# Kernel tuning notes

Measured on AMD Instinct MI355X. Metric: run time of the kernel, lower is better.

## Reference

```python
"""One layer of a bidirectional hybrid encoder trunk.

Layer = three sandwich-normed sub-layers on the residual stream x:
  1. parallel token-mixer block (Griffin-style gated merge):
       h = RMSNorm(x); ONE combined projection h @ w_in gives q/k/v for the
       dilated sliding-window attention heads (3 head groups, LongNet mixture of
       dilations), q/k/v for the differential-attention heads, and two
       D_MODEL-wide gate pre-activations. Each branch output is projected to
       D_MODEL, merged by per-channel sigmoid gates, then one output projection,
       post-RMSNorm, residual add.
  2. cross-attention (4 heads) into 256 memory tokens, sandwich-normed.
  3. squared-ReLU MLP (4*D_MODEL hidden), sandwich-normed.
Inputs : x (BATCH, SEQ, D_MODEL) f32, mem (BATCH, 256, D_MODEL) f32,
         positions (BATCH, SEQ) int32, plus per-layer weights (leading DEPTH axis).
Output : (BATCH, SEQ, D_MODEL).
"""
import jax, jax.numpy as jnp
from jax import lax
import numpy as np

D_MODEL = 4096
BATCH = 2
SEQ = 4096
DEPTH = 1

HEAD_DIM = 128
DIL_CONFIGS = ((128, 1), (512, 4), (2048, 16))
N_DIL_GROUPS = 3
DIL_HEADS = 8
DIL_WIDTH = N_DIL_GROUPS * DIL_HEADS * HEAD_DIM
DIL_OUT_WIDTH = DIL_HEADS * HEAD_DIM
DIFF_HEADS = 8
DIFF_QK_WIDTH = DIFF_HEADS * 2 * HEAD_DIM
DIFF_V_DIM = 2 * HEAD_DIM
DIFF_V_WIDTH = DIFF_HEADS * DIFF_V_DIM
MEM_LEN = 256
MEM_HEADS = 4
MEM_WIDTH = MEM_HEADS * HEAD_DIM
D_FF = 4 * D_MODEL
ROPE_THETA = 10000.0
Q_BLOCK = 128
NORM_EPS = 1e-6
MASK_VALUE = -1e30
IN_SPLITS = (DIL_WIDTH, DIL_WIDTH, DIL_WIDTH,
             DIFF_QK_WIDTH, DIFF_QK_WIDTH, DIFF_V_WIDTH,
             D_MODEL, D_MODEL)
D_IN = DIL_WIDTH * 3 + DIFF_QK_WIDTH * 2 + DIFF_V_WIDTH + 2 * D_MODEL


def _split_points():
    pts, acc = [], 0
    for s in IN_SPLITS[:-1]:
        acc += s
        pts.append(acc)
    return pts


def rms_norm(x, g):
    xf = x.astype(jnp.float32)
    y = xf * lax.rsqrt(jnp.mean(xf * xf, axis=-1, keepdims=True) + NORM_EPS)
    return (y * g.astype(jnp.float32)).astype(x.dtype)


def rope(x, positions):
    """Rotary embedding over the full last dim. x: (B, S, ..., D); positions: (B, S)."""
    d = x.shape[-1]
    inv_freq = ROPE_THETA ** (-jnp.arange(0, d, 2, dtype=jnp.float32) / d)
    ang = positions.astype(jnp.float32)[..., None] * inv_freq
    ang = ang.reshape(ang.shape[:2] + (1,) * (x.ndim - 3) + (d // 2,))
    cos, sin = jnp.cos(ang), jnp.sin(ang)
    xf = x.astype(jnp.float32)
    x1, x2 = xf[..., : d // 2], xf[..., d // 2:]
    out = jnp.concatenate([x1 * cos - x2 * sin, x2 * cos + x1 * sin], axis=-1)
    return out.astype(x.dtype)


def dilated_attention(q, k, v):
    """Bidirectional dilated sliding-window attention, LongNet mixture of dilations.
    q, k, v: (B, S, G, H, D). Group g attends, for each query i, to keys
    i + j*dil_g for |j*dil_g| <= window_g/2 (gathered by stride). Group outputs
    for head slot h are merged with weights proportional to their softmax
    denominators (softmax over the groups' log-sum-exp). Returns (B, S, H*D)."""
    b, s, g_n, h_n, d = q.shape
    nb = s // Q_BLOCK
    scale = HEAD_DIM ** -0.5
    q_blocks = q.reshape(b, nb, Q_BLOCK, g_n, h_n, d).transpose(1, 0, 2, 3, 4, 5)

    def one_block(args):
        q_blk, blk = args
        qpos = blk * Q_BLOCK + jnp.arange(Q_BLOCK)
        outs, lses = [], []
        for g, (window, dil) in enumerate(DIL_CONFIGS):
            n_side = window // (2 * dil)
            offsets = jnp.arange(-n_side, n_side + 1) * dil
            idx = qpos[:, None] + offsets[None, :]
            valid = (idx >= 0) & (idx < s)
            idx = jnp.clip(idx, 0, s - 1)
            k_sel = k[:, :, g][:, idx]
            v_sel = v[:, :, g][:, idx]
            sc = jnp.einsum('bqhd,bqjhd->bhqj', q_blk[:, :, g], k_sel,
                            preferred_element_type=jnp.float32) * scale
            sc = jnp.where(valid[None, None], sc, MASK_VALUE)
            m = jnp.max(sc, axis=-1, keepdims=True)
            p = jnp.exp(sc - m)
            l = jnp.sum(p, axis=-1, keepdims=True)
            o = jnp.einsum('bhqj,bqjhd->bqhd', p, v_sel.astype(jnp.float32))
            o = o / l.transpose(0, 2, 1, 3)
            outs.append(o)
            lses.append((m + jnp.log(l))[..., 0].transpose(0, 2, 1))
        o_all = jnp.stack(outs, axis=0)
        alpha = jax.nn.softmax(jnp.stack(lses, axis=0), axis=0)[..., None]
        return jnp.sum(alpha * o_all, axis=0).astype(q.dtype)

    out = lax.map(one_block, (q_blocks, jnp.arange(nb)))
    return out.transpose(1, 0, 2, 3, 4).reshape(b, s, h_n * d)


def differential_attention(q, k, v, lam, lam_init, subln):
    """Bidirectional differential attention (Diff Transformer).
    q, k: (B, S, H, 2, D); v: (B, S, H, 2D). attn = softmax(q1 k1) - lam * softmax(q2 k2);
    per-head RMSNorm, scaled by (1 - lam_init). Swept over 128-query blocks.
    Returns (B, S, H*2D)."""
    b, s, h_n, _, d = q.shape
    nb = s // Q_BLOCK
    scale = HEAD_DIM ** -0.5
    q_blocks = q.reshape(b, nb, Q_BLOCK, h_n, 2, d).transpose(1, 0, 2, 3, 4, 5)
    v32 = v.astype(jnp.float32)

    def one_block(q_blk):
        sc = jnp.einsum('bqhcd,bkhcd->bchqk', q_blk, k,
                        preferred_element_type=jnp.float32) * scale
        a = jax.nn.softmax(sc, axis=-1)
        attn = a[:, 0] - lam * a[:, 1]
        o = jnp.einsum('bhqk,bkhe->bqhe', attn, v32)
        o = rms_norm(o, subln) * (1.0 - lam_init)
        return o.astype(q.dtype)

    out = lax.map(one_block, q_blocks)
    return out.transpose(1, 0, 2, 3, 4).reshape(b, s, h_n * DIFF_V_DIM)


def memory_cross_attention(h, m, w_q, w_kv, w_o):
    b, s, _ = h.shape
    q = (h @ w_q).reshape(b, s, MEM_HEADS, HEAD_DIM)
    kv = m @ w_kv
    k, v = jnp.split(kv, 2, axis=-1)
    k = k.reshape(b, m.shape[1], MEM_HEADS, HEAD_DIM)
    v = v.reshape(b, m.shape[1], MEM_HEADS, HEAD_DIM)
    sc = jnp.einsum('bshd,bmhd->bhsm', q, k,
                    preferred_element_type=jnp.float32) * HEAD_DIM ** -0.5
    a = jax.nn.softmax(sc, axis=-1)
    o = jnp.einsum('bhsm,bmhd->bshd', a, v.astype(jnp.float32)).astype(h.dtype)
    return o.reshape(b, s, MEM_WIDTH) @ w_o


def setup_inputs(seed: int = 0) -> dict:
    key = jax.random.key(seed)
    ks = jax.random.split(key, 24)
    f32 = jnp.float32

    def dense(k, fan_in, fan_out):
        return jax.random.normal(k, (DEPTH, fan_in, fan_out), f32) * fan_in ** -0.5

    def gain(k, n):
        return 1.0 + 0.05 * jax.random.normal(k, (DEPTH, n), f32)

    return {
        "x": jax.random.normal(ks[0], (BATCH, SEQ, D_MODEL), f32),
        "mem": jax.random.normal(ks[1], (BATCH, MEM_LEN, D_MODEL), f32),
        "positions": (jnp.arange(SEQ, dtype=jnp.int32)[None, :]
                      + jax.random.randint(ks[2], (BATCH, 1), 0, 1024, dtype=jnp.int32)),
        "norm_mix_pre": gain(ks[3], D_MODEL),
        "w_in": dense(ks[4], D_MODEL, D_IN),
        "w_a": dense(ks[5], DIL_OUT_WIDTH, D_MODEL),
        "w_b": dense(ks[6], DIFF_V_WIDTH, D_MODEL),
        "w_mix_out": dense(ks[7], D_MODEL, D_MODEL),
        "norm_mix_post": gain(ks[8], D_MODEL),
        "lambda_q1": 0.1 * jax.random.normal(ks[9], (DEPTH, HEAD_DIM), f32),
        "lambda_k1": 0.1 * jax.random.normal(ks[10], (DEPTH, HEAD_DIM), f32),
        "lambda_q2": 0.1 * jax.random.normal(ks[11], (DEPTH, HEAD_DIM), f32),
        "lambda_k2": 0.1 * jax.random.normal(ks[12], (DEPTH, HEAD_DIM), f32),
        "diff_subln": gain(ks[13], DIFF_V_DIM),
        "norm_mem_pre": gain(ks[14], D_MODEL),
        "norm_mem_kv": gain(ks[15], D_MODEL),
        "w_mem_q": dense(ks[16], D_MODEL, MEM_WIDTH),
        "w_mem_kv": dense(ks[17], D_MODEL, 2 * MEM_WIDTH),
        "w_mem_o": dense(ks[18], MEM_WIDTH, D_MODEL),
        "norm_mem_post": gain(ks[19], D_MODEL),
        "norm_mlp_pre": gain(ks[20], D_MODEL),
        "w_mlp_up": dense(ks[21], D_MODEL, D_FF),
        "w_mlp_down": dense(ks[22], D_FF, D_MODEL),
        "norm_mlp_post": gain(ks[23], D_MODEL),
    }


def reference(x, mem, positions, norm_mix_pre, w_in, w_a, w_b, w_mix_out, norm_mix_post,
              lambda_q1, lambda_k1, lambda_q2, lambda_k2, diff_subln,
              norm_mem_pre, norm_mem_kv, w_mem_q, w_mem_kv, w_mem_o, norm_mem_post,
              norm_mlp_pre, w_mlp_up, w_mlp_down, norm_mlp_post):
    b, s, _ = x.shape
    for layer in range(DEPTH):
        h = rms_norm(x, norm_mix_pre[layer])
        proj = h @ w_in[layer]
        qa, ka, va, qb, kb, vb, ga, gb = jnp.split(proj, _split_points(), axis=-1)

        qa = rope(qa.reshape(b, s, N_DIL_GROUPS, DIL_HEADS, HEAD_DIM), positions)
        ka = rope(ka.reshape(b, s, N_DIL_GROUPS, DIL_HEADS, HEAD_DIM), positions)
        va = va.reshape(b, s, N_DIL_GROUPS, DIL_HEADS, HEAD_DIM)
        out_a = dilated_attention(qa, ka, va)

        qb = rope(qb.reshape(b, s, DIFF_HEADS, 2, HEAD_DIM), positions)
        kb = rope(kb.reshape(b, s, DIFF_HEADS, 2, HEAD_DIM), positions)
        vb = vb.reshape(b, s, DIFF_HEADS, DIFF_V_DIM)
        lam_init = 0.8 - 0.6 * float(np.exp(-0.3 * layer))
        lam = (jnp.exp(jnp.sum(lambda_q1[layer].astype(jnp.float32) * lambda_k1[layer].astype(jnp.float32)))
               - jnp.exp(jnp.sum(lambda_q2[layer].astype(jnp.float32) * lambda_k2[layer].astype(jnp.float32)))
               + lam_init)
        out_b = differential_attention(qb, kb, vb, lam, lam_init, diff_subln[layer])

        merged = (jax.nn.sigmoid(ga) * (out_a @ w_a[layer])
                  + jax.nn.sigmoid(gb) * (out_b @ w_b[layer]))
        x = x + rms_norm(merged @ w_mix_out[layer], norm_mix_post[layer])

        h = rms_norm(x, norm_mem_pre[layer])
        m = rms_norm(mem, norm_mem_kv[layer])
        y = memory_cross_attention(h, m, w_mem_q[layer], w_mem_kv[layer], w_mem_o[layer])
        x = x + rms_norm(y, norm_mem_post[layer])

        h = rms_norm(x, norm_mlp_pre[layer])
        u = jnp.square(jax.nn.relu(h @ w_mlp_up[layer]))
        x = x + rms_norm(u @ w_mlp_down[layer], norm_mlp_post[layer])
    return x
```

## Files before the change

### kernel.hip

```cpp
#include <hip/hip_runtime.h>
#include <cstdio>
#include <cstdint>

constexpr int DM = 4096, BATCH = 2, SEQ = 4096, MTOK = BATCH * SEQ;
constexpr int HD = 128;
constexpr int DIL_W = 3072, DIFF_QK = 2048, DIFF_V = 2048;
constexpr int C_QA = 0, C_KA = 3072, C_VA = 6144, C_QB = 9216, C_KB = 11264, C_VB = 13312, C_GA = 15360, C_GB = 19456, D_IN = 23552;
constexpr int MEM_LEN = 256, MROWS = BATCH * MEM_LEN, MEM_W = 512, D_FF = 16384;
constexpr float NORM_EPS = 1e-6f;
constexpr float ATT_SCALE = 0.088388347648318440f;

constexpr size_t MiB = 1u << 20;
constexpr size_t WS_CTL = 0, CTL_ZERO_BYTES = 1 * MiB;
constexpr size_t WS_ROPE = 2 * MiB;
constexpr size_t WS_SA = 6 * MiB;
constexpr size_t WS_SB = 6 * MiB + 64 * 1024;
constexpr size_t WS_SU = 6 * MiB + 128 * 1024;
constexpr size_t WS_SD = 6 * MiB + 160 * 1024, WS_WSUM = 6 * MiB + 176 * 1024;
constexpr size_t WS_SA0 = 6 * MiB + 192 * 1024, WS_SBIN = 6 * MiB + 256 * 1024;
constexpr size_t WS_SA4 = 6 * MiB + 384 * 1024, WS_SA5 = 6 * MiB + 416 * 1024, WS_SBA = 6 * MiB + 448 * 1024, WS_SBB = 6 * MiB + 464 * 1024;
constexpr int CW_UMAX = 65536;
constexpr size_t WS_WIN = 8 * MiB;
constexpr size_t WS_W8 = WS_WIN + 48 * MiB;
constexpr size_t WS_H8 = WS_WIN + 116 * MiB;
constexpr size_t WS_WA = WS_WIN + 184 * MiB;
constexpr size_t WS_WB = WS_WA + 8 * MiB;
constexpr size_t WS_WMIX = WS_WB + 16 * MiB;
constexpr size_t WS_WMQ = WS_WMIX + 32 * MiB;
constexpr size_t WS_WMKV = WS_WMQ + 4 * MiB;
constexpr size_t WS_WMO = WS_WMKV + 8 * MiB;
constexpr size_t WS_WUP = WS_WMO + 4 * MiB;
constexpr size_t WS_WDN = WS_WUP + 128 * MiB;
constexpr size_t WS_H = WS_WDN + 128 * MiB;
constexpr size_t WS_MB = WS_H + 64 * MiB;
constexpr size_t WS_PROJ = WS_MB + 4 * MiB;
constexpr size_t WS_U = WS_PROJ;
constexpr size_t WS_OD = WS_PROJ + 368 * MiB;
constexpr size_t WS_LSE = WS_OD + 96 * MiB;
constexpr size_t WS_OBR = WS_LSE + 1 * MiB;
constexpr size_t WS_DTMP = WS_OBR + 64 * MiB;
constexpr size_t WS_OA = WS_DTMP + 32 * MiB;
constexpr size_t WS_OBN = WS_OA + 16 * MiB;
constexpr size_t WS_MERGED = WS_OBN + 32 * MiB;
constexpr size_t WS_Y = WS_MERGED + 64 * MiB;
constexpr size_t WS_Q2 = WS_Y + 128 * MiB;
constexpr size_t WS_KV2 = WS_Q2 + 8 * MiB;
constexpr size_t WS_O2 = WS_KV2 + 1 * MiB;
constexpr size_t WS_END = WS_O2 + 8 * MiB;
constexpr int CW_TMO = 0, CW_CODE = 1, CW_BAR = 4096;

constexpr int RING_OFF = 0, RING_BYTES = 131072;
constexpr int LDSCTL_OFF = 133120, MISC_OFF = LDSCTL_OFF + 320;
constexpr int LDS_BYTES = 147456;
// ... 201 lines not shown
                    f32x4 v1 = __builtin_convertvector(__builtin_bit_cast(i32x4, acc[ai][bj][m][1]), f32x4) * (sbv[bj][1] * sr);
#pragma unroll
                    for (int j = 0; j < 4; ++j) { const float a = fmaxf(v0[j], 0.f), b = fmaxf(v1[j], 0.f); v0[j] = a * a; v1[j] = b * b; }
                    u32x4 w; w.x = cvt_pk_bf16(v0[0], v0[1]); w.y = cvt_pk_bf16(v0[2], v0[3]); w.z = cvt_pk_bf16(v1[0], v1[1]); w.w = cvt_pk_bf16(v1[2], v1[3]);
                    *(u32x4*)(rowp + bj * HALF) = w;
#pragma unroll
                    for (int j = 0; j < 4; ++j) { const unsigned wj = w[j]; rp = __builtin_elementwise_max(rp, __builtin_bit_cast(u16x2, wj)); } }
                unsigned rmx = (unsigned)(rp.x > rp.y ? rp.x : rp.y) << 16;
                { const unsigned a = (unsigned)__shfl_xor((int)rmx, 16); rmx = rmx > a ? rmx : a; const unsigned b = (unsigned)__shfl_xor((int)rmx, 32); rmx = rmx > b ? rmx : b; }
                if (fq == 0) atomicMax(umax + r, rmx); }
    }
};
struct EpiI8Down {
    static constexpr bool PERM = true, AFTER_DRAIN = false, ROPEMAP = false;
    bf16_t* O; int ldc; const float* sa; const float* sb; const int* wsum;
    __device__ __forceinline__ void operator()(const f32x4 (&acc)[2][2][4][2], const Unit& u, int wr, int wc, int fr, int fq) const {
        const int row0 = u.pm * BM + wr * 64 + fr, col0 = u.pn * BM + wc * 32 + 8 * fq;
        f32x4 sbv[2][2], off[2][2];
#pragma unroll
        for (int bj = 0; bj < 2; ++bj)
#pragma unroll
            for (int n = 0; n < 2; ++n) { sbv[bj][n] = *(const f32x4*)(sb + col0 + bj * HALF + 4 * n); off[bj][n] = __builtin_convertvector(*(const i32x4*)(wsum + col0 + bj * HALF + 4 * n), f32x4) * 128.f; }
        float srv[8];
#pragma unroll
        for (int i = 0; i < 8; ++i) srv[i] = sa[(size_t)(row0 + (i >> 2) * HALF + (i & 3) * 16)];
#pragma unroll
        for (int ai = 0; ai < 2; ++ai)
#pragma unroll
            for (int m = 0; m < 4; ++m) { const size_t r = (size_t)(row0 + ai * HALF + m * 16); const float sr = srv[ai * 4 + m]; bf16_t* rowp = O + r * ldc + col0;
#pragma unroll
                for (int bj = 0; bj < 2; ++bj) {
                    const f32x4 v0 = (__builtin_convertvector(__builtin_bit_cast(i32x4, acc[ai][bj][m][0]), f32x4) + off[bj][0]) * (sbv[bj][0] * sr);
                    const f32x4 v1 = (__builtin_convertvector(__builtin_bit_cast(i32x4, acc[ai][bj][m][1]), f32x4) + off[bj][1]) * (sbv[bj][1] * sr);
                    u32x4 w; w.x = cvt_pk_bf16(v0[0], v0[1]); w.y = cvt_pk_bf16(v0[2], v0[3]); w.z = cvt_pk_bf16(v1[0], v1[1]); w.w = cvt_pk_bf16(v1[2], v1[3]);
                    *(u32x4*)(rowp + bj * HALF) = w; } }
    }
};
__device__ __forceinline__ float bfl(unsigned w) { return __builtin_bit_cast(float, w << 16); }
__device__ __forceinline__ float bfh(unsigned w) { return __builtin_bit_cast(float, w & 0xffff0000u); }
template <bool ADD> struct EpiGate {
    static constexpr bool PERM = true, AFTER_DRAIN = false, ROPEMAP = false;
    bf16_t* O; int ldc; const bf16_t* gate; int ldg;
    __device__ __forceinline__ void operator()(const f32x4 (&acc)[2][2][4][2], const Unit& u, int wr, int wc, int fr, int fq) const {
        const int row0 = u.pm * BM + wr * 64 + fr, col0 = u.pn * BM + wc * 32 + 8 * fq;
#pragma unroll
        for (int am = 0; am < 4; ++am) { const int ai = am >> 1;
            u32x4 gv[4][2], pv[4][2];
#pragma unroll
            for (int m = 2 * (am & 1); m < 2 * (am & 1) + 2; ++m) { const size_t r = (size_t)(row0 + ai * HALF + m * 16);
#pragma unroll
                for (int bj = 0; bj < 2; ++bj) { gv[m][bj] = *(const u32x4*)(gate + r * ldg + col0 + bj * HALF); if (ADD) pv[m][bj] = *(const u32x4*)(O + r * ldc + col0 + bj * HALF); } }
#pragma unroll
            for (int m = 2 * (am & 1); m < 2 * (am & 1) + 2; ++m) { const size_t r = (size_t)(row0 + ai * HALF + m * 16); bf16_t* rowp = O + r * ldc + col0;
#pragma unroll
                for (int bj = 0; bj < 2; ++bj) { f32x4 v0 = acc[ai][bj][m][0], v1 = acc[ai][bj][m][1];
                    const u32x4 g = gv[m][bj];
                    v0[0] *= bfl(g.x); v0[1] *= bfh(g.x); v0[2] *= bfl(g.y); v0[3] *= bfh(g.y); v1[0] *= bfl(g.z); v1[1] *= bfh(g.z); v1[2] *= bfl(g.w); v1[3] *= bfh(g.w);
                    if (ADD) { const u32x4 p = pv[m][bj];
                        v0[0] += bfl(p.x); v0[1] += bfh(p.x); v0[2] += bfl(p.y); v0[3] += bfh(p.y); v1[0] += bfl(p.z); v1[1] += bfh(p.z); v1[2] += bfl(p.w); v1[3] += bfh(p.w); }
                    u32x4 w; w.x = cvt_pk_bf16(v0[0], v0[1]); w.y = cvt_pk_bf16(v0[2], v0[3]); w.z = cvt_pk_bf16(v1[0], v1[1]); w.w = cvt_pk_bf16(v1[2], v1[3]);
                    *(u32x4*)(rowp + bj * HALF) = w; } } }
    }
};
template <bool ADD> struct EpiGateI8 {
    static constexpr bool PERM = true, AFTER_DRAIN = false, ROPEMAP = false;
    bf16_t* O; int ldc; const bf16_t* gate; int ldg; const float* sa; const float* sb;
// ... 332 lines not shown
template <int D> __device__ __forceinline__ void vf_load(VFrag& f, int vb) {
  constexpr int B = (D >> 2) * 16384 + (D & 3) * 512;
  f.l0 = tr_read<B + 0 * 4096>(vb); f.h0 = tr_read<B + 0 * 4096 + 2048>(vb); f.l1 = tr_read<B + 1 * 4096>(vb); f.h1 = tr_read<B + 1 * 4096 + 2048>(vb);
  f.l2 = tr_read<B + 2 * 4096>(vb); f.h2 = tr_read<B + 2 * 4096 + 2048>(vb); f.l3 = tr_read<B + 3 * 4096>(vb); f.h3 = tr_read<B + 3 * 4096 + 2048>(vb);
}
__device__ __forceinline__ void vf_mma(f32x16& od, const VFrag& f, bf16x8 pa0, bf16x8 pa1, bf16x8 pa2, bf16x8 pa3) {
#define PK(L, H) (bf16x8){L[0], L[1], L[2], L[3], H[0], H[1], H[2], H[3]}
  od = __builtin_amdgcn_mfma_f32_32x32x16_bf16(pa0, PK(f.l0, f.h0), od, 0, 0, 0);
  od = __builtin_amdgcn_mfma_f32_32x32x16_bf16(pa1, PK(f.l1, f.h1), od, 0, 0, 0);
  od = __builtin_amdgcn_mfma_f32_32x32x16_bf16(pa2, PK(f.l2, f.h2), od, 0, 0, 0);
  od = __builtin_amdgcn_mfma_f32_32x32x16_bf16(pa3, PK(f.l3, f.h3), od, 0, 0, 0);
#undef PK
}
__device__ __forceinline__ void pv_wide(f32x16* o, int vb, bf16x8 pa0, bf16x8 pa1, bf16x8 pa2, bf16x8 pa3) {
  VFrag A, B;
#define VW(n) do { asm volatile("s_waitcnt lgkmcnt(" #n ")" ::: "memory"); SBAR(); } while (0)
  vf_load<0>(A, vb);
  vf_load<1>(B, vb); VW(8); vf_mma(o[0], A, pa0, pa1, pa2, pa3); SBAR();
  vf_load<2>(A, vb); VW(8); vf_mma(o[1], B, pa0, pa1, pa2, pa3); SBAR();
  vf_load<3>(B, vb); VW(8); vf_mma(o[2], A, pa0, pa1, pa2, pa3); SBAR();
  vf_load<4>(A, vb); VW(8); vf_mma(o[3], B, pa0, pa1, pa2, pa3); SBAR();
  vf_load<5>(B, vb); VW(8); vf_mma(o[4], A, pa0, pa1, pa2, pa3); SBAR();
  vf_load<6>(A, vb); VW(8); vf_mma(o[5], B, pa0, pa1, pa2, pa3); SBAR();
  vf_load<7>(B, vb); VW(8); vf_mma(o[6], A, pa0, pa1, pa2, pa3); SBAR();
  VW(0); vf_mma(o[7], B, pa0, pa1, pa2, pa3);
#undef VW
}
constexpr int DP_K = 0, DP_V = 32768, DP_P = 98304, DP_X = 131072;
#define DP_BAR() do { asm volatile("s_waitcnt vmcnt(0) lgkmcnt(0)" ::: "memory"); __builtin_amdgcn_s_barrier(); asm volatile("" ::: "memory"); } while (0)
__device__ __forceinline__ void diff_pass(const bf16* __restrict__ Qb, const bf16* __restrict__ Kh, const bf16* __restrict__ Vh, int ld, int NT, char* lds, bf16* Ob, int pfq) {
  int tid = threadIdx.x; asm volatile("" : "+v"(tid));
  const int wid = __builtin_amdgcn_readfirstlane(tid >> 6), lane = tid & 63, r32 = lane & 31, hi = lane >> 5, g = wid & 3;
  const bool prod = wid < 4;
  unsigned koff[4], voff[4];
#pragma unroll
  for (int i = 0; i < 4; ++i) { const int p = g * 4 + i, row = p * 4 + (lane >> 4), cpos = (lane & 15) * 16; koff[i] = (unsigned)(row * ld * 2 + (cpos ^ ((row & 7) << 4))); }
#pragma unroll
  for (int i = 0; i < 4; ++i) { const int p = wid * 4 + i, hf = p >> 4, sub = (p & 15) * 2 + (lane >> 5), kk = (sub >> 2) * 8 + ((lane & 31) >> 2);
    const int k = (kk & ~0xC) | ((kk & 4) << 1) | ((kk & 8) >> 1), col = hf * 128 + (sub & 3) * 32 + (lane & 3) * 8; voff[i] = (unsigned)(k * ld * 2 + col * 2); }
  const long tstep = (long)64 * ld * 2;
  typedef __attribute__((address_space(3))) unsigned lds_u32;
#define DP_DMA_K(t, b) do { if (prod) { const char* _s = (const char*)Kh + (long)(t) * tstep; _Pragma("unroll") for (int _i = 0; _i < 4; ++_i) \
    __builtin_amdgcn_global_load_lds((const unsigned*)(_s + koff[_i]), (lds_u32*)(lds + DP_K + (b) * 16384 + (g * 4 + _i) * 1024), 16, 0, 0); } } while (0)
#define DP_DMA_V(t, b) do { const char* _s = (const char*)Vh + (long)(t) * tstep; _Pragma("unroll") for (int _i = 0; _i < 4; ++_i) \
    __builtin_amdgcn_global_load_lds((const unsigned*)(_s + voff[_i]), (lds_u32*)(lds + DP_V + (b) * 32768 + (wid * 4 + _i) * 1024), 16, 0, 0); } while (0)
  float* xg = (float*)(lds + DP_X) + g * 64;
  char* pg = lds + DP_P + g * 4096 + lane * 16;
  DP_DMA_K(0, 0); DP_DMA_V(0, 0); DP_DMA_K(1, 1);
#define DP_ISSUE(s) do { if ((s) + 2 < NT) DP_DMA_K((s) + 2, (s) & 1); if ((s) + 1 < NT) DP_DMA_V((s) + 1, ((s) + 1) & 1); } while (0)
  const int pl = 12 * pfq + lane; const unsigned pfo = pl < 128 ? (unsigned)((pl >> 1) * ld * 2 + (pl & 1) * 128) : (unsigned)(((pl - 128) >> 2) * ld * 2 + ((pl - 128) & 3) * 128);
  const char* pfb = pl < 128 ? (const char*)Kh : (const char*)Vh;
#define DP_PF(s) do { if (lane < 12) { const int _t = ((s) + 4 < NT) ? (s) + 4 : NT - 1; \
    __builtin_amdgcn_global_load_lds((const unsigned*)(pfb + (long)_t * tstep + pfo), (lds_u32*)(lds + 143360), 4, 0, 0); } } while (0)
#define DP_BAR1() do { asm volatile("s_waitcnt vmcnt(1) lgkmcnt(0)" ::: "memory"); __builtin_amdgcn_s_barrier(); asm volatile("" ::: "memory"); } while (0)
  if (prod) {
    float m_reg = NEG_BIG, l_reg = 0.f; bf16x8 qv[8];
    { const unsigned qo = (unsigned)((g * 32 + r32) * ld + hi * 8) * 2u;
#pragma unroll
      for (int d0 = 0; d0 < 8; ++d0) qv[d0] = *reinterpret_cast<const bf16x8*>((const char*)Qb + qo + d0 * 32); }
    DP_BAR();
#define DP_SCORE(j) do { f32x16 p0, p1; float mn, al; bf16x8 pa0, pa1, pa2, pa3; \
    qkt<true>(p0, p1, (const bf16*)(lds + DP_K + ((j) & 1) * 16384), nullptr, qv, r32, hi); partialSM(p0, p1, m_reg, mn, al); finishSM(p0, p1, al, l_reg, pa0, pa1, pa2, pa3); \
    char* _p = pg + ((j) & 1) * 16384; *reinterpret_cast<bf16x8*>(_p) = pa0; *reinterpret_cast<bf16x8*>(_p + 1024) = pa1; *reinterpret_cast<bf16x8*>(_p + 2048) = pa2; *reinterpret_cast<bf16x8*>(_p + 3072) = pa3; \
    float* _x = xg + ((j) & 1) * 256; const bool _any = __any(al < 1.f); if (hi == 0) _x[r32] = al; if (lane == 0) _x[32] = _any ? 1.f : 0.f; } while (0)
    DP_SCORE(0);
    DP_BAR();
    for (int s = 0; s < NT; ++s) { DP_ISSUE(s); if (s + 1 < NT) DP_SCORE(s + 1); DP_BAR(); }
    if (hi == 0) xg[r32] = l_reg;
    DP_BAR();
  } else {
    f32x16 o[8];
#pragma unroll
    for (int d = 0; d < 8; ++d) o[d] = f32x16{};
    DP_BAR();
    DP_BAR();
    for (int s = 0; s < NT; ++s) {
// ... 306 lines not shown
        if (r < MTOK) { const int m = r;
            rms_row_to_i8(a.x + (size_t)m * DM, a.g_mix_pre, ws + WS_OBR + (size_t)m * DM, (float*)(ws + WS_SA0) + m, lane, (bf16*)(ws + WS_H) + (size_t)m * DM);
            const float ang = (float)a.pos[m] * INV_FREQ[lane];
            const double rev = (double)ang * 0.15915494309189533577;
            const float fr = (float)(rev - __builtin_floor(rev));
            float2 cs; cs.x = __builtin_amdgcn_cosf(fr); cs.y = __builtin_amdgcn_sinf(fr);
            ((float2*)(ws + WS_ROPE))[(size_t)m * 64 + lane] = cs; return; } r -= MTOK;
        rms_row_to_bf16(a.mem + (size_t)r * DM, a.g_mem_kv, (bf16*)(ws + WS_MB) + (size_t)r * DM, lane); return;
    }
    if (q == 1) {
        if (r < QI_A) { p0_transpose_item(a.w_a, 1024, DM, (bf16*)(ws + WS_WA), scr, r, lane); return; } r -= QI_A;
        if (r < QI_B) { p0_transpose_item(a.w_b, 2048, DM, (bf16*)(ws + WS_WB), scr, r, lane); return; } r -= QI_B;
        if (r < QI_MIX) { p0_transpose_item(a.w_mix, DM, DM, (bf16*)(ws + WS_WMIX), scr, r, lane); return; } r -= QI_MIX;
        if (r < QI_MQ) { p0_transpose_item(a.w_mq, DM, 512, (bf16*)(ws + WS_WMQ), scr, r, lane); return; } r -= QI_MQ;
        p0_transpose_item(a.w_mo, 512, DM, (bf16*)(ws + WS_WMO), scr, r, lane);
    }
}
__device__ __forceinline__ void q_drain(Frame& F, const Args& a, int q, int cw, int n) {
    LAS float* scr = (LAS float*)(F.lds + RING_OFF + F.wave * 16384);
    int lane = F.lane; asm volatile("" : "+v"(lane));
    constexpr int BATCH_ITEMS = 8;
    for (;;) {
        unsigned base = 0;
        if (lane == 0) base = __hip_atomic_fetch_add((unsigned*)(F.ctl + cw), (unsigned)BATCH_ITEMS, __ATOMIC_RELAXED, __HIP_MEMORY_SCOPE_AGENT);
        base = (unsigned)__builtin_amdgcn_readfirstlane((int)base);
        if (base >= (unsigned)n) break;
        const int e = ((int)base + BATCH_ITEMS < n) ? (int)base + BATCH_ITEMS : n;
        for (int it = (int)base; it < e; ++it) q_item(a, q, it, scr, lane);
    }
}
__device__ __forceinline__ unsigned pk4_i8(const f32x4 v, float inv) { const int a = (int)__builtin_rintf(v.x * inv), b = (int)__builtin_rintf(v.y * inv), c = (int)__builtin_rintf(v.z * inv), d = (int)__builtin_rintf(v.w * inv);
    return (unsigned)(a & 255) | ((unsigned)(b & 255) << 8) | ((unsigned)(c & 255) << 16) | ((unsigned)d << 24); }
__device__ __forceinline__ float amax4(const f32x4 v) { return fmaxf(fmaxf(fabsf(v.x), fabsf(v.y)), fmaxf(fabsf(v.z), fabsf(v.w))); }
__device__ __forceinline__ void thin_mix_row(const bf16* OD, const float* LSE, const bf16* OBR, const bf16* OBR2, float lam, const float* subln, unsigned char* OA8, float* sa4, bf16* OBN, int row, int lane) {
    { const int h = lane >> 3;
      const float l0 = LSE[((size_t)0 * MTOK + row) * 8 + h], l1 = LSE[((size_t)1 * MTOK + row) * 8 + h], l2 = LSE[((size_t)2 * MTOK + row) * 8 + h];
      const float mx = fmaxf(l0, fmaxf(l1, l2)); float e0 = __expf(l0 - mx), e1 = __expf(l1 - mx), e2 = __expf(l2 - mx); const float inv = 1.f / (e0 + e1 + e2); e0 *= inv; e1 *= inv; e2 *= inv;
      const GAS v2u* p0 = (const GAS v2u*)(OD + ((size_t)0 * MTOK + row) * 1024) + lane * 4; const GAS v2u* p1 = (const GAS v2u*)(OD + ((size_t)1 * MTOK + row) * 1024) + lane * 4;
      const GAS v2u* p2 = (const GAS v2u*)(OD + ((size_t)2 * MTOK + row) * 1024) + lane * 4; f32x4 v[4]; float am = 0.f;
#pragma unroll
      for (int j = 0; j < 4; ++j) { f32x4 a, b, c; unpack4(__builtin_nontemporal_load(p0 + j), a); unpack4(__builtin_nontemporal_load(p1 + j), b); unpack4(__builtin_nontemporal_load(p2 + j), c); v[j] = a * e0 + b * e1 + c * e2; am = fmaxf(am, amax4(v[j])); }
      am = wave_max(am); const float qi = am > 0.f ? 127.f / am : 0.f; if (lane == 0) sa4[row] = am * (1.f / 127.f);
      v4u w;
#pragma unroll
      for (int j = 0; j < 4; ++j) w[j] = pk4_i8(v[j], qi);
      ((GAS v4u*)(OA8 + (size_t)row * 1024))[lane] = w; }
    { const GAS v2u* p = (const GAS v2u*)(OBR + (size_t)row * 2048) + lane; const GAS v2u* p2 = (const GAS v2u*)(OBR2 + (size_t)row * 2048) + lane; const f32x4 g = ((const GAS f32x4*)subln)[lane]; GAS v2u* o = (GAS v2u*)(OBN + (size_t)row * 2048) + lane;
      v2u aw[8], bw[8];
#pragma unroll
      for (int h = 0; h < 8; ++h) { aw[h] = __builtin_nontemporal_load(p + 64 * h); bw[h] = __builtin_nontemporal_load(p2 + 64 * h); }
#pragma unroll
      for (int h = 0; h < 8; ++h) { f32x4 a, b; unpack4(aw[h], a); unpack4(bw[h], b); const f32x4 v = a - b * lam; const float s = wave_sum((v.x * v.x + v.y * v.y) + (v.z * v.z + v.w * v.w));
          const float rstd = 0.8f / sqrtf(s * (1.f / 256.f) + NORM_EPS); v2u w; w.x = pk2(v.x * rstd * g.x, v.y * rstd * g.y); w.y = pk2(v.z * rstd * g.z, v.w * rstd * g.w); o[64 * h] = w; } }
}

#ifndef PG8_SP2
#define PG8_SP2 true
#endif
#ifndef PG8_ALIGN
#define PG8_ALIGN true
#endif
#ifndef MK_FP8_SP2
#define MK_FP8_SP2 true
#endif
#ifndef MK_FP8_ALIGN
#define MK_FP8_ALIGN true
#endif
#ifndef MK_QREG_DIFF
#define MK_QREG_DIFF true
#endif
#ifndef MK_QREG_CROSS
#define MK_QREG_CROSS true
#endif
constexpr int NPHASE = 15;
#ifndef MK_FAST
#define MK_FAST 0x7FFFu
#endif
constexpr unsigned FAST = MK_FAST;
__global__ void __launch_bounds__(NWAVES * 64, 2) mk_fwd(Args args) {
    extern __shared__ __attribute__((aligned(16))) unsigned char lds[];
    Frame F;
    F.lds = (LAS unsigned char*)lds;
    F.MISC = (volatile LAS unsigned*)(F.lds + MISC_OFF);
    F.tid = threadIdx.x; F.lane = F.tid & 63; F.wave = __builtin_amdgcn_readfirstlane(F.tid >> 6);
    F.G = gridDim.x; { const int bx = blockIdx.x; F.vcu = (F.G % 8 == 0) ? (bx % 8) * (F.G / 8) + bx / 8 : bx; }
    F.ctl = (gu32*)(args.ws + WS_CTL);
// ... 35 lines not shown
        for (int u = F.vcu; u < BATCH * 8 * (SEQ / 128); u += F.G) {
            const int b = u / (8 * (SEQ / 128)), h = (u / (SEQ / 128)) % 8, qb = u % (SEQ / 128);
            const size_t row0 = (size_t)b * SEQ + (size_t)qb * 128;
            for (int c = 0; c < 2; ++c)
                att::diff_pass(PROJ + row0 * D_IN + C_QB + (h * 2 + c) * 128, PROJ + (size_t)b * SEQ * D_IN + C_KB + (h * 2 + c) * 128, PROJ + (size_t)b * SEQ * D_IN + C_VB + h * 256,
                               D_IN, SEQ / 64, alds, (c == 0 ? OBR : OBR2) + row0 * 2048 + h * 256, qb);
        }
#endif
#ifndef MK_NO_DIL
        for (int u = F.vcu; u < 768; u += F.G) {
            const int g = u >> 8, v = u & 255, b = v >> 7, h = (v >> 4) & 7, rq = v & 15;
            const int dil = (g == 0) ? 1 : (g == 1 ? 4 : 16), res = rq % dil, qblk = rq / dil, L = SEQ / dil;
            const int q0 = qblk * 256, NT = (g == 2) ? 4 : 6; int t0 = q0 / 64 - 1; t0 = t0 < 0 ? 0 : t0; t0 = (t0 > L / 64 - NT) ? (L / 64 - NT) : t0;
            const size_t base = ((size_t)b * SEQ + res) * D_IN + (g * 8 + h) * 128; const long ld = (long)dil * D_IN;
            att::f32x16 o[4]; float m_reg, l_reg;
            att::body<true, false>(PROJ + base + (size_t)q0 * ld + C_QA, ld, PROJ + base + (size_t)(t0 * 64) * ld + C_KA, PROJ + base + (size_t)(t0 * 64) * ld + C_VA, ld, NT, q0 - t0 * 64, alds, o, m_reg, l_reg);
            float rli[16]; att::row_recip(alds, l_reg, rli);
                int ln_ = F.lane; asm volatile("" : "+v"(ln_)); const int r32 = ln_ & 31, hi = ln_ >> 5;
            const size_t tok0 = (size_t)b * SEQ + res + (size_t)(q0 + wid * 32) * dil;
            bf16* Ow = OD + ((size_t)g * MTOK + tok0) * 1024 + h * 128 + r32;
#pragma unroll
            for (int r = 0; r < 16; ++r) { bf16* p = Ow + (size_t)att::crow(r, hi) * dil * 1024;
#pragma unroll
                for (int d0 = 0; d0 < 4; ++d0) p[d0 * 32] = (bf16)f2bf(o[d0][r] * rli[r]); }
            if (hi == 0) LSE[((size_t)g * MTOK + tok0 + (size_t)r32 * dil) * 8 + h] = m_reg * att::SCALE + __logf(l_reg);
        }
#endif
        SEAM(2);
    }
    if (IN(3)) {
        const float ld1 = wave_sum(args.lq1[F.lane] * args.lk1[F.lane] + args.lq1[F.lane + 64] * args.lk1[F.lane + 64]);
        const float ld2 = wave_sum(args.lq2[F.lane] * args.lk2[F.lane] + args.lq2[F.lane + 64] * args.lk2[F.lane + 64]);
        const float lam = __expf(ld1) - __expf(ld2) + 0.2f;
        for (int m = gw; m < MTOK; m += NGW) thin_mix_row(OD, LSE, OBR, OBR2, lam, args.subln, (unsigned char*)OA, (float*)(ws + WS_SA4), OBN, m, F.lane);
        for (int n = gw; n < DM; n += NGW) quant_row_bf16_i8<2>(WA + (size_t)n * 1024, ws + WS_DTMP + (size_t)n * 1024, (float*)(ws + WS_SBA) + n, F.lane);
        { const GAS f32x4* k0 = (const GAS f32x4*)(ws + WS_Y + 64 * MiB); const GAS f32x4* k1 = (const GAS f32x4*)(ws + WS_Y + 68 * MiB); GAS v2u* ko = (GAS v2u*)KV2;
          for (int c = F.vcu * (NWAVES * 64) + F.tid; c < MROWS * 1024 / 4; c += F.G * NWAVES * 64) { const f32x4 a = k0[c], b = k1[c]; v2u o; o.x = pk2(a.x + b.x, a.y + b.y); o.y = pk2(a.z + b.z, a.w + b.w); ko[c] = o; } }
        SEAM(3); }
    if (IN(4)) { pg8::Gemm g{OA, (const bf16*)(ws + WS_DTMP), MTOK, DM, 1024, 1024, 1024}; pg8::StaticOrder S; S.init(MTOK, DM, F.G, (int)blockIdx.x);
        pg8::EpiGateI8<false> E{MERGED, DM, PROJ + C_GA, D_IN, (const float*)(ws + WS_SA4), (const float*)(ws + WS_SBA)};
        pg8::gemm_phase<pg8::EpiGateI8<false>, pg8::StaticOrder, PG8_ALIGN, PG8_SP2, false, true>(F.lds + RING_OFF, g, S, E); }
    if (IN(5)) { pg8::Gemm g{OBN, WB, MTOK, DM, 2048, 2048, 2048}; pg8::StaticOrder S; S.init(MTOK, DM, F.G, (int)blockIdx.x);
        pg8::EpiGate<true> E{MERGED, DM, PROJ + C_GB, D_IN};
        pg8::gemm_phase<pg8::EpiGate<true>, pg8::StaticOrder, PG8_ALIGN, PG8_SP2>(F.lds + RING_OFF, g, S, E); SEAM(5); }
    if (IN(6)) { pg8::Gemm g{MERGED, WMIX, MTOK, DM, DM, DM, DM}; pg8::StaticOrder S; S.init(MTOK, DM, F.G, (int)blockIdx.x);
        pg8::EpiBf16<0> E{Y, DM};
        pg8::gemm_phase<pg8::EpiBf16<0>, pg8::StaticOrder, PG8_ALIGN, PG8_SP2>(F.lds + RING_OFF, g, S, E); SEAM(6); }
    if (IN(7)) { for (int m = gw; m < MTOK; m += NGW) norm_res_row<false, true>(Y + (size_t)m * DM, args.g_mix_post, args.x + (size_t)m * DM, XR + (size_t)m * DM, args.g_mem_pre, H + (size_t)m * DM, F.lane); SEAM(7); }
    if (IN(8)) {
        pg8::Gemm g{H, WMQ, MTOK, 512, DM, DM, DM}; pg8::StaticOrder S; S.init(MTOK, 512, F.G, (int)blockIdx.x);
        pg8::EpiBf16<0> E{Q2, 512};
        pg8::gemm_phase<pg8::EpiBf16<0>, pg8::StaticOrder, PG8_ALIGN, PG8_SP2>(F.lds + RING_OFF, g, S, E);
#ifndef MK_NO_CROSS
        pg8::Unit u8;
        if (S.next(0, u8)) {
            VM_WAIT(); __builtin_amdgcn_fence(__ATOMIC_ACQUIRE, "agent"); VM_WAIT(); __syncthreads();
            char* alds = (char*)lds + RING_OFF; const int wid = F.wave;
            const size_t row0 = (size_t)u8.pm * 256; const int b = u8.pm / (SEQ / 256);
            for (int hh = 2 * u8.pn; hh < 2 * u8.pn + 2; ++hh) {
                att::f32x16 o[4]; float m_reg, l_reg;
                att::body<false, MK_QREG_CROSS>(Q2 + row0 * 512 + hh * 128, 512, KV2 + (size_t)b * MEM_LEN * 1024 + hh * 128, KV2 + (size_t)b * MEM_LEN * 1024 + 512 + hh * 128, 1024, MEM_LEN / 64, 0, alds, o, m_reg, l_reg);
                float rli[16]; att::row_recip(alds, l_reg, rli);
                int ln_ = F.lane; asm volatile("" : "+v"(ln_)); const int r32 = ln_ & 31, hi = ln_ >> 5;
                bf16* Ow = O2 + (row0 + wid * 32) * 512 + hh * 128 + r32;
#pragma unroll
                for (int r = 0; r < 16; ++r) { bf16* p = Ow + (size_t)att::crow(r, hi) * 512;
#pragma unroll
                    for (int d0 = 0; d0 < 4; ++d0) { const float v = o[d0][r] * rli[r]; const float nb = __shfl_xor(v, 1); if (!(ln_ & 1)) *(unsigned*)(p + d0 * 32) = pk2(v, nb); } }
            }
            __syncthreads();
        }
#endif
        for (;;) { if (F.tid == 0) F.MISC[16] = __hip_atomic_fetch_add((unsigned*)(F.ctl + CW_QJ), 1u, __ATOMIC_RELAXED, __HIP_MEMORY_SCOPE_AGENT);
            __syncthreads(); const int job = (int)F.MISC[16]; __syncthreads();
            if (job >= D_FF / 32 + 4 * (DM / 32)) break;
            if (job < D_FF / 32) colblock32_i8<false>(args.w_up, D_FF, 32 * job, 0, ws + WS_WIN + (size_t)(32 * job) * DM, DM, (float*)(ws + WS_SB) + 32 * job, F.lds + RING_OFF, F.tid);
            else { const int jd = job - D_FF / 32, cb = jd >> 2, kq = jd & 3;
                colblock32_i8<true>(args.w_dn, DM, 32 * cb, 4096 * kq, ws + WS_DTMP + (size_t)(32 * cb) * D_FF + 4096 * kq, D_FF, (float*)(ws + WS_SD) + 32 * cb, F.lds + RING_OFF, F.tid,
                                    (unsigned*)(F.ctl + CW_DMAX) + 32 * cb, (unsigned*)(F.ctl + CW_DCNT) + cb, (int*)(F.ctl + CW_DSUM) + 32 * cb); } }
        SEAM(8);
// ... 265 lines not shown
```

Measured before the change: 3.277 ms.

## Quantize diff-branch and mix-out GEMMs to int8 with per-row scales

Moves the differential-branch projection (OBN @ WB) and the mix output projection (MERGED @ WMIX) from bf16 to int8 GEMMs. Each uses per-row activation scales and per-column weight scales, dequantized in new epilogues. thin_mix_row now emits int8 with a row absmax scale, and WB and WMIX are quantized in stage 3. MERGED is quantized in a new pass before the mix GEMM, which needs an extra grid barrier. Separately, the K DMA in diff_pass is spread over all waves instead of only the producer waves. The goal is higher int8 matrix throughput and fewer bytes moved, at the cost of extra quantization passes, one more barrier, and lower numerical accuracy.

```diff
diff --git a/kernel.hip b/kernel.hip
--- a/kernel.hip
+++ b/kernel.hip
@@ -19,6 +19,7 @@
 constexpr size_t WS_SD = 6 * MiB + 160 * 1024, WS_WSUM = 6 * MiB + 176 * 1024;
 constexpr size_t WS_SA0 = 6 * MiB + 192 * 1024, WS_SBIN = 6 * MiB + 256 * 1024;
 constexpr size_t WS_SA4 = 6 * MiB + 384 * 1024, WS_SA5 = 6 * MiB + 416 * 1024, WS_SBA = 6 * MiB + 448 * 1024, WS_SBB = 6 * MiB + 464 * 1024;
+constexpr size_t WS_SBMIX = 6 * MiB + 512 * 1024, WS_SAM = 6 * MiB + 544 * 1024;
 constexpr int CW_UMAX = 65536;
 constexpr size_t WS_WIN = 8 * MiB;
 constexpr size_t WS_W8 = WS_WIN + 48 * MiB;
@@ -286,6 +287,29 @@
                 for (int bj = 0; bj < 2; ++bj) {
                     const f32x4 v0 = (__builtin_convertvector(__builtin_bit_cast(i32x4, acc[ai][bj][m][0]), f32x4) + off[bj][0]) * (sbv[bj][0] * sr);
                     const f32x4 v1 = (__builtin_convertvector(__builtin_bit_cast(i32x4, acc[ai][bj][m][1]), f32x4) + off[bj][1]) * (sbv[bj][1] * sr);
+                    u32x4 w; w.x = cvt_pk_bf16(v0[0], v0[1]); w.y = cvt_pk_bf16(v0[2], v0[3]); w.z = cvt_pk_bf16(v1[0], v1[1]); w.w = cvt_pk_bf16(v1[2], v1[3]);
+                    *(u32x4*)(rowp + bj * HALF) = w; } }
+    }
+};
+struct EpiI8Bf16 {
+    static constexpr bool PERM = true, AFTER_DRAIN = false, ROPEMAP = false;
+    bf16_t* O; int ldc; const float* sa; const float* sb;
+    __device__ __forceinline__ void operator()(const f32x4 (&acc)[2][2][4][2], const Unit& u, int wr, int wc, int fr, int fq) const {
+        const int row0 = u.pm * BM + wr * 64 + fr, col0 = u.pn * BM + wc * 32 + 8 * fq;
+        f32x4 sbv[2][2];
+#pragma unroll
+        for (int bj = 0; bj < 2; ++bj) { sbv[bj][0] = *(const f32x4*)(sb + col0 + bj * HALF); sbv[bj][1] = *(const f32x4*)(sb + col0 + bj * HALF + 4); }
+        float srv[8];
+#pragma unroll
+        for (int i = 0; i < 8; ++i) srv[i] = sa[(size_t)(row0 + (i >> 2) * HALF + (i & 3) * 16)];
+#pragma unroll
+        for (int ai = 0; ai < 2; ++ai)
+#pragma unroll
+            for (int m = 0; m < 4; ++m) { const size_t r = (size_t)(row0 + ai * HALF + m * 16); const float sr = srv[ai * 4 + m]; bf16_t* rowp = O + r * ldc + col0;
+#pragma unroll
+                for (int bj = 0; bj < 2; ++bj) {
+                    const f32x4 v0 = __builtin_convertvector(__builtin_bit_cast(i32x4, acc[ai][bj][m][0]), f32x4) * (sbv[bj][0] * sr);
+                    const f32x4 v1 = __builtin_convertvector(__builtin_bit_cast(i32x4, acc[ai][bj][m][1]), f32x4) * (sbv[bj][1] * sr);
                     u32x4 w; w.x = cvt_pk_bf16(v0[0], v0[1]); w.y = cvt_pk_bf16(v0[2], v0[3]); w.z = cvt_pk_bf16(v1[0], v1[1]); w.w = cvt_pk_bf16(v1[2], v1[3]);
                     *(u32x4*)(rowp + bj * HALF) = w; } }
     }
@@ -684,16 +708,16 @@
   int tid = threadIdx.x; asm volatile("" : "+v"(tid));
   const int wid = __builtin_amdgcn_readfirstlane(tid >> 6), lane = tid & 63, r32 = lane & 31, hi = lane >> 5, g = wid & 3;
   const bool prod = wid < 4;
-  unsigned koff[4], voff[4];
-#pragma unroll
-  for (int i = 0; i < 4; ++i) { const int p = g * 4 + i, row = p * 4 + (lane >> 4), cpos = (lane & 15) * 16; koff[i] = (unsigned)(row * ld * 2 + (cpos ^ ((row & 7) << 4))); }
+  unsigned koff[2], voff[4];
+#pragma unroll
+  for (int i = 0; i < 2; ++i) { const int p = wid * 2 + i, row = p * 4 + (lane >> 4), cpos = (lane & 15) * 16; koff[i] = (unsigned)(row * ld * 2 + (cpos ^ ((row & 7) << 4))); }
 #pragma unroll
   for (int i = 0; i < 4; ++i) { const int p = wid * 4 + i, hf = p >> 4, sub = (p & 15) * 2 + (lane >> 5), kk = (sub >> 2) * 8 + ((lane & 31) >> 2);
     const int k = (kk & ~0xC) | ((kk & 4) << 1) | ((kk & 8) >> 1), col = hf * 128 + (sub & 3) * 32 + (lane & 3) * 8; voff[i] = (unsigned)(k * ld * 2 + col * 2); }
   const long tstep = (long)64 * ld * 2;
   typedef __attribute__((address_space(3))) unsigned lds_u32;
-#define DP_DMA_K(t, b) do { if (prod) { const char* _s = (const char*)Kh + (long)(t) * tstep; _Pragma("unroll") for (int _i = 0; _i < 4; ++_i) \
-    __builtin_amdgcn_global_load_lds((const unsigned*)(_s + koff[_i]), (lds_u32*)(lds + DP_K + (b) * 16384 + (g * 4 + _i) * 1024), 16, 0, 0); } } while (0)
+#define DP_DMA_K(t, b) do { const char* _s = (const char*)Kh + (long)(t) * tstep; _Pragma("unroll") for (int _i = 0; _i < 2; ++_i) \
+    __builtin_amdgcn_global_load_lds((const unsigned*)(_s + koff[_i]), (lds_u32*)(lds + DP_K + (b) * 16384 + (wid * 2 + _i) * 1024), 16, 0, 0); } while (0)
 #define DP_DMA_V(t, b) do { const char* _s = (const char*)Vh + (long)(t) * tstep; _Pragma("unroll") for (int _i = 0; _i < 4; ++_i) \
     __builtin_amdgcn_global_load_lds((const unsigned*)(_s + voff[_i]), (lds_u32*)(lds + DP_V + (b) * 32768 + (wid * 4 + _i) * 1024), 16, 0, 0); } while (0)
   float* xg = (float*)(lds + DP_X) + g * 64;
@@ -1066,7 +1090,7 @@
 __device__ __forceinline__ unsigned pk4_i8(const f32x4 v, float inv) { const int a = (int)__builtin_rintf(v.x * inv), b = (int)__builtin_rintf(v.y * inv), c = (int)__builtin_rintf(v.z * inv), d = (int)__builtin_rintf(v.w * inv);
     return (unsigned)(a & 255) | ((unsigned)(b & 255) << 8) | ((unsigned)(c & 255) << 16) | ((unsigned)d << 24); }
 __device__ __forceinline__ float amax4(const f32x4 v) { return fmaxf(fmaxf(fabsf(v.x), fabsf(v.y)), fmaxf(fabsf(v.z), fabsf(v.w))); }
-__device__ __forceinline__ void thin_mix_row(const bf16* OD, const float* LSE, const bf16* OBR, const bf16* OBR2, float lam, const float* subln, unsigned char* OA8, float* sa4, bf16* OBN, int row, int lane) {
+__device__ __forceinline__ void thin_mix_row(const bf16* OD, const float* LSE, const bf16* OBR, const bf16* OBR2, float lam, const float* subln, unsigned char* OA8, float* sa4, unsigned char* OB8, float* sa5, int row, int lane) {
     { const int h = lane >> 3;
       const float l0 = LSE[((size_t)0 * MTOK + row) * 8 + h], l1 = LSE[((size_t)1 * MTOK + row) * 8 + h], l2 = LSE[((size_t)2 * MTOK + row) * 8 + h];
       const float mx = fmaxf(l0, fmaxf(l1, l2)); float e0 = __expf(l0 - mx), e1 = __expf(l1 - mx), e2 = __expf(l2 - mx); const float inv = 1.f / (e0 + e1 + e2); e0 *= inv; e1 *= inv; e2 *= inv;
@@ -1079,13 +1103,17 @@
 #pragma unroll
       for (int j = 0; j < 4; ++j) w[j] = pk4_i8(v[j], qi);
       ((GAS v4u*)(OA8 + (size_t)row * 1024))[lane] = w; }
-    { const GAS v2u* p = (const GAS v2u*)(OBR + (size_t)row * 2048) + lane; const GAS v2u* p2 = (const GAS v2u*)(OBR2 + (size_t)row * 2048) + lane; const f32x4 g = ((const GAS f32x4*)subln)[lane]; GAS v2u* o = (GAS v2u*)(OBN + (size_t)row * 2048) + lane;
+    { const GAS v2u* p = (const GAS v2u*)(OBR + (size_t)row * 2048) + lane; const GAS v2u* p2 = (const GAS v2u*)(OBR2 + (size_t)row * 2048) + lane; const f32x4 g = ((const GAS f32x4*)subln)[lane]; f32x4 y[8]; float am = 0.f;
       v2u aw[8], bw[8];
 #pragma unroll
       for (int h = 0; h < 8; ++h) { aw[h] = __builtin_nontemporal_load(p + 64 * h); bw[h] = __builtin_nontemporal_load(p2 + 64 * h); }
 #pragma unroll
       for (int h = 0; h < 8; ++h) { f32x4 a, b; unpack4(aw[h], a); unpack4(bw[h], b); const f32x4 v = a - b * lam; const float s = wave_sum((v.x * v.x + v.y * v.y) + (v.z * v.z + v.w * v.w));
-          const float rstd = 0.8f / sqrtf(s * (1.f / 256.f) + NORM_EPS); v2u w; w.x = pk2(v.x * rstd * g.x, v.y * rstd * g.y); w.y = pk2(v.z * rstd * g.z, v.w * rstd * g.w); o[64 * h] = w; } }
+          const float rstd = 0.8f / sqrtf(s * (1.f / 256.f) + NORM_EPS); y[h] = (f32x4){v.x * rstd * g.x, v.y * rstd * g.y, v.z * rstd * g.z, v.w * rstd * g.w}; am = fmaxf(am, amax4(y[h])); }
+      am = wave_max(am); const float qi = am > 0.f ? 127.f / am : 0.f; if (lane == 0) sa5[row] = am * (1.f / 127.f);
+      GAS unsigned* o = (GAS unsigned*)(OB8 + (size_t)row * 2048) + lane;
+#pragma unroll
+      for (int h = 0; h < 8; ++h) o[64 * h] = pk4_i8(y[h], qi); }
 }
 
 #ifndef PG8_SP2
@@ -1187,20 +1215,25 @@
         const float ld1 = wave_sum(args.lq1[F.lane] * args.lk1[F.lane] + args.lq1[F.lane + 64] * args.lk1[F.lane + 64]);
         const float ld2 = wave_sum(args.lq2[F.lane] * args.lk2[F.lane] + args.lq2[F.lane + 64] * args.lk2[F.lane + 64]);
         const float lam = __expf(ld1) - __expf(ld2) + 0.2f;
-        for (int m = gw; m < MTOK; m += NGW) thin_mix_row(OD, LSE, OBR, OBR2, lam, args.subln, (unsigned char*)OA, (float*)(ws + WS_SA4), OBN, m, F.lane);
-        for (int n = gw; n < DM; n += NGW) quant_row_bf16_i8<2>(WA + (size_t)n * 1024, ws + WS_DTMP + (size_t)n * 1024, (float*)(ws + WS_SBA) + n, F.lane);
+        for (int m = gw; m < MTOK; m += NGW) thin_mix_row(OD, LSE, OBR, OBR2, lam, args.subln, (unsigned char*)OA, (float*)(ws + WS_SA4), (unsigned char*)OBN, (float*)(ws + WS_SA5), m, F.lane);
+        for (int n = gw; n < DM; n += NGW) { quant_row_bf16_i8<2>(WA + (size_t)n * 1024, ws + WS_DTMP + (size_t)n * 1024, (float*)(ws + WS_SBA) + n, F.lane);
+            quant_row_bf16_i8<4>(WB + (size_t)n * 2048, ws + WS_DTMP + 4 * MiB + (size_t)n * 2048, (float*)(ws + WS_SBB) + n, F.lane);
+            quant_row_bf16_i8(WMIX + (size_t)n * DM, ws + WS_WIN + (size_t)n * DM, (float*)(ws + WS_SBMIX) + n, F.lane); }
         { const GAS f32x4* k0 = (const GAS f32x4*)(ws + WS_Y + 64 * MiB); const GAS f32x4* k1 = (const GAS f32x4*)(ws + WS_Y + 68 * MiB); GAS v2u* ko = (GAS v2u*)KV2;
           for (int c = F.vcu * (NWAVES * 64) + F.tid; c < MROWS * 1024 / 4; c += F.G * NWAVES * 64) { const f32x4 a = k0[c], b = k1[c]; v2u o; o.x = pk2(a.x + b.x, a.y + b.y); o.y = pk2(a.z + b.z, a.w + b.w); ko[c] = o; } }
         SEAM(3); }
     if (IN(4)) { pg8::Gemm g{OA, (const bf16*)(ws + WS_DTMP), MTOK, DM, 1024, 1024, 1024}; pg8::StaticOrder S; S.init(MTOK, DM, F.G, (int)blockIdx.x);
         pg8::EpiGateI8<false> E{MERGED, DM, PROJ + C_GA, D_IN, (const float*)(ws + WS_SA4), (const float*)(ws + WS_SBA)};
         pg8::gemm_phase<pg8::EpiGateI8<false>, pg8::StaticOrder, PG8_ALIGN, PG8_SP2, false, true>(F.lds + RING_OFF, g, S, E); }
-    if (IN(5)) { pg8::Gemm g{OBN, WB, MTOK, DM, 2048, 2048, 2048}; pg8::StaticOrder S; S.init(MTOK, DM, F.G, (int)blockIdx.x);
-        pg8::EpiGate<true> E{MERGED, DM, PROJ + C_GB, D_IN};
-        pg8::gemm_phase<pg8::EpiGate<true>, pg8::StaticOrder, PG8_ALIGN, PG8_SP2>(F.lds + RING_OFF, g, S, E); SEAM(5); }
-    if (IN(6)) { pg8::Gemm g{MERGED, WMIX, MTOK, DM, DM, DM, DM}; pg8::StaticOrder S; S.init(MTOK, DM, F.G, (int)blockIdx.x);
-        pg8::EpiBf16<0> E{Y, DM};
-        pg8::gemm_phase<pg8::EpiBf16<0>, pg8::StaticOrder, PG8_ALIGN, PG8_SP2>(F.lds + RING_OFF, g, S, E); SEAM(6); }
+    if (IN(5)) { pg8::Gemm g{OBN, (const bf16*)(ws + WS_DTMP + 4 * MiB), MTOK, DM, 2048, 2048, 2048}; pg8::StaticOrder S; S.init(MTOK, DM, F.G, (int)blockIdx.x);
+        pg8::EpiGateI8<true> E{MERGED, DM, PROJ + C_GB, D_IN, (const float*)(ws + WS_SA5), (const float*)(ws + WS_SBB)};
+        pg8::gemm_phase<pg8::EpiGateI8<true>, pg8::StaticOrder, PG8_ALIGN, PG8_SP2, false, true>(F.lds + RING_OFF, g, S, E); SEAM(5); }
+    if (IN(6)) { unsigned char* M8 = ws + WS_WIN + 32 * MiB;
+        for (int m = gw; m < MTOK; m += NGW) quant_row_bf16_i8(MERGED + (size_t)m * DM, M8 + (size_t)m * DM, (float*)(ws + WS_SAM) + m, F.lane);
+        xcd_barrier(bar);
+        pg8::Gemm g{(const bf16*)M8, (const bf16*)(ws + WS_WIN), MTOK, DM, DM, DM, DM}; pg8::StaticOrder S; S.init(MTOK, DM, F.G, (int)blockIdx.x);
+        pg8::EpiI8Bf16 E{Y, DM, (const float*)(ws + WS_SAM), (const float*)(ws + WS_SBMIX)};
+        pg8::gemm_phase<pg8::EpiI8Bf16, pg8::StaticOrder, PG8_ALIGN, PG8_SP2, false, true>(F.lds + RING_OFF, g, S, E); SEAM(6); }
     if (IN(7)) { for (int m = gw; m < MTOK; m += NGW) norm_res_row<false, true>(Y + (size_t)m * DM, args.g_mix_post, args.x + (size_t)m * DM, XR + (size_t)m * DM, args.g_mem_pre, H + (size_t)m * DM, F.lane); SEAM(7); }
     if (IN(8)) {
         pg8::Gemm g{H, WMQ, MTOK, 512, DM, DM, DM}; pg8::StaticOrder S; S.init(MTOK, 512, F.G, (int)blockIdx.x);
```

Result: faster. 3.147 ms, median of 2 (-4.0%).
